# Performance work log

Measured on AMD Instinct MI355X. Metric: run time of the kernel, lower is better.

## Reference

```python
import math
import jax, jax.numpy as jnp
from jax import lax

D_MODEL = 1024
BATCH = 8
SEQ = 2048
DEPTH = 2
DEC_BATCH = 128
DEC_SEQ = 4

D_RNN = D_MODEL
LRU_HEADS = 16
LRU_BLOCK = D_RNN // LRU_HEADS
CONV_W = 4
LRU_C = 8.0
D_S5 = D_MODEL
S5_GROUP = 16
S5_GROUPS = D_S5 // S5_GROUP
S5_STATE = 64
S5_CHUNK = 128
D_FF = int(math.ceil(8 * D_MODEL / 3 / 256)) * 256
DN_ALPHA = (2 * DEPTH) ** 0.25
DN_BETA = (8 * DEPTH) ** -0.25
LN_EPS = 1e-5
N_ADA = 6
SPLITS = [D_RNN, 2 * D_RNN, 2 * D_RNN + D_S5, 2 * D_RNN + D_S5 + D_MODEL]
N_IN = 2 * D_RNN + D_S5 + 2 * D_MODEL


def layer_norm(x, g, b):
    xf = x.astype(jnp.float32)
    mu = xf.mean(-1, keepdims=True)
    var = jnp.square(xf - mu).mean(-1, keepdims=True)
    y = (xf - mu) * lax.rsqrt(var + LN_EPS) * g.astype(jnp.float32) + b.astype(jnp.float32)
    return y.astype(x.dtype)


def causal_conv(u, buf, w, b):
    T = u.shape[1]
    full = jnp.concatenate([buf.astype(u.dtype), u], axis=1)
    y = b + sum(full[:, k:k + T] * w[k] for k in range(CONV_W))
    return y, full[:, -(CONV_W - 1):]


def _lin_op(l, r):
    a1, b1 = l
    a2, b2 = r
    return a1 * a2, a2 * b1 + b2


def _clin_op(l, r):
    a1r, a1i, b1r, b1i = l
    a2r, a2i, b2r, b2i = r
    return (a2r * a1r - a2i * a1i, a2r * a1i + a2i * a1r,
            a2r * b1r - a2i * b1i + b2r, a2r * b1i + a2i * b1r + b2i)


def rg_lru(v, h0, w_gates, b_gates, lam):
    Bn, T, _ = v.shape
    vb = v.reshape(Bn, T, LRU_HEADS, LRU_BLOCK)
    g = jnp.einsum('bthi,ghij->gbthj', vb, w_gates).reshape(2, Bn, T, D_RNN)
    gates = jax.nn.sigmoid(g.astype(jnp.float32) + b_gates.astype(jnp.float32)[:, None, None, :])
    r, i = gates[0], gates[1]
    log_a = -LRU_C * r * jax.nn.softplus(-lam.astype(jnp.float32))
    a = jnp.exp(log_a)
    bterm = jnp.sqrt(-jnp.expm1(2.0 * log_a)) * (i * v.astype(jnp.float32))
    bterm = bterm.at[:, 0].add(a[:, 0] * h0.astype(jnp.float32))
    _, h = lax.associative_scan(_lin_op, (a, bterm), axis=1)
    return h, h[:, -1]


def s5_discretise(a_re, a_im, log_dt, b_re, b_im):
    a_re = a_re.astype(jnp.float32)
    a_im = a_im.astype(jnp.float32)
    b_re = b_re.astype(jnp.float32)
    b_im = b_im.astype(jnp.float32)
    dt = jnp.exp(log_dt.astype(jnp.float32))[:, None]
    mag = jnp.exp(a_re * dt)
    abar_re, abar_im = mag * jnp.cos(a_im * dt), mag * jnp.sin(a_im * dt)
    nr, ni = abar_re - 1.0, abar_im
    den = a_re * a_re + a_im * a_im
    fr = (nr * a_re + ni * a_im) / den
    fi = (ni * a_re - nr * a_im) / den
    bb_re = fr[..., None] * b_re - fi[..., None] * b_im
    bb_im = fr[..., None] * b_im + fi[..., None] * b_re
    return abar_re, abar_im, bb_re, bb_im


def s5_scan(u, h0_re, h0_im, a_re, a_im, bb_re, bb_im, c_re, c_im):
    Bn, T, G, Q = u.shape
    L = math.gcd(T, S5_CHUNK)
    n = T // L
    uc = u.reshape(Bn, n, L, G, Q).swapaxes(0, 1)
    c_re = c_re.astype(jnp.float32)
    c_im = c_im.astype(jnp.float32)

    def body(carry, u_blk):
        hr, hi = carry
        br = jnp.einsum('blgq,gpq->blgp', u_blk, bb_re)
        bi = jnp.einsum('blgq,gpq->blgp', u_blk, bb_im)
        br = br.at[:, 0].add(a_re * hr - a_im * hi)
        bi = bi.at[:, 0].add(a_re * hi + a_im * hr)
        ar = jnp.broadcast_to(a_re, br.shape)
        ai = jnp.broadcast_to(a_im, bi.shape)
        _, _, xr, xi = lax.associative_scan(_clin_op, (ar, ai, br, bi), axis=1)
        y = jnp.einsum('blgp,gqp->blgq', xr, c_re) - jnp.einsum('blgp,gqp->blgq', xi, c_im)
        return (xr[:, -1], xi[:, -1]), y

    (hr, hi), ys = lax.scan(body, (h0_re.astype(jnp.float32), h0_im.astype(jnp.float32)), uc)
    return ys.swapaxes(0, 1).reshape(Bn, T, G, Q), hr, hi


def _layer(x, c, h0, conv0, sr0, si0, w_ada, b_ada, w_in, b_in, w_conv, b_conv,
           w_lru_gates, b_lru_gates, lru_lambda, w_lru_out, s5_a_re, s5_a_im, s5_log_dt,
           s5_b_re, s5_b_im, s5_c_re, s5_c_im, s5_d, w_s5_glu, w_out, ln1_g, ln1_b,
           w_ffn_up, w_ffn_down, ln2_g, ln2_b):
    dt = x.dtype
    Bn, T, _ = x.shape
    ada = (jax.nn.silu(c) @ w_ada + b_ada).reshape(Bn, N_ADA, D_MODEL)[:, :, None, :]
    sh1, sc1, g1, sh2, sc2, g2 = (ada[:, k] for k in range(N_ADA))
    u = x * (1 + sc1) + sh1
    z = u @ w_in + b_in
    z_lru, z_gate, z_s5, m_a, m_b = jnp.split(z, SPLITS, axis=-1)
    v, conv_new = causal_conv(z_lru, conv0, w_conv, b_conv)
    h, h_last = rg_lru(v, h0, w_lru_gates, b_lru_gates, lru_lambda)
    br_a = (h.astype(dt) * jax.nn.gelu(z_gate)) @ w_lru_out
    abr, abi, bbr, bbi = s5_discretise(s5_a_re, s5_a_im, s5_log_dt, s5_b_re, s5_b_im)
    us = z_s5.astype(jnp.float32).reshape(Bn, T, S5_GROUPS, S5_GROUP)
    ys, sr, si = s5_scan(us, sr0, si0, abr, abi, bbr, bbi, s5_c_re, s5_c_im)
    ys = ys.reshape(Bn, T, D_S5) + s5_d.astype(jnp.float32) * z_s5.astype(jnp.float32)
    gl = jax.nn.gelu(ys.astype(dt)) @ w_s5_glu
    br_b = gl[..., :D_MODEL] * jax.nn.sigmoid(gl[..., D_MODEL:])
    mixed = (jax.nn.sigmoid(m_a) * br_a + jax.nn.sigmoid(m_b) * br_b) @ w_out
    x = layer_norm(DN_ALPHA * x + g1 * mixed, ln1_g, ln1_b)
    u2 = x * (1 + sc2) + sh2
    hf = u2 @ w_ffn_up
    f = (jax.nn.silu(hf[..., :D_FF]) * hf[..., D_FF:]) @ w_ffn_down
    x = layer_norm(DN_ALPHA * x + g2 * f, ln2_g, ln2_b)
    return x, h_last.astype(dt), conv_new.astype(dt), sr.astype(dt), si.astype(dt)


def setup_inputs(seed: int = 0) -> dict:
    key = jax.random.key(seed)
    ks = iter(jax.random.split(key, 48))
    nrm = lambda shape, s: jax.random.normal(next(ks), shape, jnp.float32) * s
    d = {}
    d['x_prompt'] = nrm((BATCH, SEQ, D_MODEL), 1.0)
    d['x_sample'] = nrm((DEC_BATCH, DEC_SEQ, D_MODEL), 1.0)
    d['c_prompt'] = nrm((BATCH, D_MODEL), 1.0)
    d['c_sample'] = nrm((DEC_BATCH, D_MODEL), 1.0)
    d['state_lru_h'] = nrm((DEPTH, DEC_BATCH, D_RNN), 0.5)
    d['state_lru_conv'] = nrm((DEPTH, DEC_BATCH, CONV_W - 1, D_RNN), 1.0)
    d['state_s5_re'] = nrm((DEPTH, DEC_BATCH, S5_GROUPS, S5_STATE), 0.1)
    d['state_s5_im'] = nrm((DEPTH, DEC_BATCH, S5_GROUPS, S5_STATE), 0.1)
    d['w_ada'] = nrm((DEPTH, D_MODEL, N_ADA * D_MODEL), D_MODEL ** -0.5)
    d['b_ada'] = nrm((DEPTH, N_ADA * D_MODEL), 0.01)
    d['w_in'] = nrm((DEPTH, D_MODEL, N_IN), D_MODEL ** -0.5)
    d['b_in'] = nrm((DEPTH, N_IN), 0.01)
    d['w_conv'] = nrm((DEPTH, CONV_W, D_RNN), CONV_W ** -0.5)
    d['b_conv'] = nrm((DEPTH, D_RNN), 0.01)
    d['w_lru_gates'] = nrm((DEPTH, 2, LRU_HEADS, LRU_BLOCK, LRU_BLOCK), LRU_BLOCK ** -0.5)
    d['b_lru_gates'] = nrm((DEPTH, 2, D_RNN), 0.01)
    a_pow = jax.random.uniform(next(ks), (DEPTH, D_RNN), jnp.float32, 0.9, 0.999)
    s = a_pow ** (1.0 / LRU_C)
    d['lru_lambda'] = jnp.log(s) - jnp.log1p(-s)
    d['w_lru_out'] = nrm((DEPTH, D_RNN, D_MODEL), D_RNN ** -0.5)
    d['s5_a_re'] = -0.5 + nrm((DEPTH, S5_GROUPS, S5_STATE), 0.01)
    d['s5_a_im'] = jnp.pi * jnp.arange(S5_STATE, dtype=jnp.float32) + nrm((DEPTH, S5_GROUPS, S5_STATE), 0.01)
    d['s5_log_dt'] = jax.random.uniform(next(ks), (DEPTH, S5_GROUPS), jnp.float32, math.log(0.001), math.log(0.1))
    d['s5_b_re'] = nrm((DEPTH, S5_GROUPS, S5_STATE, S5_GROUP), (2 * S5_GROUP) ** -0.5)
    d['s5_b_im'] = nrm((DEPTH, S5_GROUPS, S5_STATE, S5_GROUP), (2 * S5_GROUP) ** -0.5)
    d['s5_c_re'] = nrm((DEPTH, S5_GROUPS, S5_GROUP, S5_STATE), (2 * S5_STATE) ** -0.5)
    d['s5_c_im'] = nrm((DEPTH, S5_GROUPS, S5_GROUP, S5_STATE), (2 * S5_STATE) ** -0.5)
    d['s5_d'] = nrm((DEPTH, D_S5), 1.0)
    d['w_s5_glu'] = nrm((DEPTH, D_S5, 2 * D_MODEL), D_S5 ** -0.5)
    d['w_out'] = nrm((DEPTH, D_MODEL, D_MODEL), D_MODEL ** -0.5 * DN_BETA)
    d['ln1_g'] = 1.0 + nrm((DEPTH, D_MODEL), 0.02)
    d['ln1_b'] = nrm((DEPTH, D_MODEL), 0.01)
    d['w_ffn_up'] = nrm((DEPTH, D_MODEL, 2 * D_FF), D_MODEL ** -0.5)
    d['w_ffn_down'] = nrm((DEPTH, D_FF, D_MODEL), D_FF ** -0.5 * DN_BETA)
    d['ln2_g'] = 1.0 + nrm((DEPTH, D_MODEL), 0.02)
    d['ln2_b'] = nrm((DEPTH, D_MODEL), 0.01)
    return d


def reference(x_prompt, x_sample, c_prompt, c_sample, state_lru_h, state_lru_conv, state_s5_re,
              state_s5_im, w_ada, b_ada, w_in, b_in, w_conv, b_conv, w_lru_gates, b_lru_gates,
              lru_lambda, w_lru_out, s5_a_re, s5_a_im, s5_log_dt, s5_b_re, s5_b_im, s5_c_re,
              s5_c_im, s5_d, w_s5_glu, w_out, ln1_g, ln1_b, w_ffn_up, w_ffn_down, ln2_g, ln2_b):
    dt = x_prompt.dtype
    Bp = x_prompt.shape[0]
    hp0 = jnp.zeros((Bp, D_RNN), dt)
    cp0 = jnp.zeros((Bp, CONV_W - 1, D_RNN), dt)
    sp0 = jnp.zeros((Bp, S5_GROUPS, S5_STATE), dt)
    yp, ys = x_prompt, x_sample
    hp, hs, cvp, cvs, srp, srs, sip, sis = [], [], [], [], [], [], [], []
    for l in range(DEPTH):
        lw = (w_ada[l], b_ada[l], w_in[l], b_in[l], w_conv[l], b_conv[l], w_lru_gates[l],
              b_lru_gates[l], lru_lambda[l], w_lru_out[l], s5_a_re[l], s5_a_im[l], s5_log_dt[l],
              s5_b_re[l], s5_b_im[l], s5_c_re[l], s5_c_im[l], s5_d[l], w_s5_glu[l], w_out[l],
              ln1_g[l], ln1_b[l], w_ffn_up[l], w_ffn_down[l], ln2_g[l], ln2_b[l])
        yp, h1, c1, r1, i1 = _layer(yp, c_prompt, hp0, cp0, sp0, sp0, *lw)
        ys, h2, c2, r2, i2 = _layer(ys, c_sample, state_lru_h[l], state_lru_conv[l],
                                    state_s5_re[l], state_s5_im[l], *lw)
        hp.append(h1); hs.append(h2); cvp.append(c1); cvs.append(c2)
        srp.append(r1); srs.append(r2); sip.append(i1); sis.append(i2)
    return (yp, ys, jnp.stack(hp), jnp.stack(hs), jnp.stack(cvp), jnp.stack(cvs),
            jnp.stack(srp), jnp.stack(srs), jnp.stack(sip), jnp.stack(sis))
```

## Files before the change

### kernel.hip

```cpp
#include <hip/hip_runtime.h>
#include <cstdio>
#include <cstdint>

#define LAS __attribute__((address_space(3)))
#define GAS __attribute__((address_space(1)))
typedef unsigned short bf16;
typedef short bf16x8 __attribute__((ext_vector_type(8)));
typedef float f32x4 __attribute__((ext_vector_type(4)));
typedef float f32x2 __attribute__((ext_vector_type(2)));
typedef unsigned u32x4 __attribute__((ext_vector_type(4)));
typedef unsigned u32x2 __attribute__((ext_vector_type(2)));

#ifndef MK_ONE_LAUNCH
#define MK_ONE_LAUNCH 1
#endif
#ifndef PH_MASK
#define PH_MASK 0xFFF
#endif
#define PH_ON(k) (((PH_MASK) >> (k)) & 1)

constexpr int D = 1024, MP = 16384, MS = 512, M = MP + MS, TSEQ = 2048, NSEQ = 136;
constexpr int NIN = 5120, DFF = 2816, NADA = 6144;
constexpr float DN_ALPHA = 1.4142135623730951f, LN_EPS = 1e-5f;
constexpr int NWAVES = 8;
// ... 484 lines not shown
    float* aux = (float*)(ws + WS_S5AUX);
    const float* are = a->in[I_ARE] + (size_t)l * 4096 + g * 64; const float* aim = a->in[I_AIM] + (size_t)l * 4096 + g * 64;
    const double dt = exp((double)a->in[I_LDT][l * 64 + g]);
    for (int e = tid; e < 1024; e += 512) {
        const int p = e >> 4, q = e & 15;
        const double ar = are[p], ai = aim[p];
        const double mag = exp(ar * dt), th = ai * dt, abr = mag * cos(th), abi = mag * sin(th);
        const double nr = abr - 1.0, ni = abi, den = ar * ar + ai * ai;
        const double fr = (nr * ar + ni * ai) / den, fi = (ni * ar - nr * ai) / den;
        const double br = a->in[I_BRE][((size_t)l * 64 + g) * 1024 + e], bi = a->in[I_BIM][((size_t)l * 64 + g) * 1024 + e];
        const float bbr = (float)(fr * br - fi * bi), bbi = (float)(fr * bi + fi * br);
        Bbr[e] = bbr; Bbi[e] = bbi;
        aux[16384 + (size_t)g * 1024 + e] = bbr; aux[16384 + 65536 + (size_t)g * 1024 + e] = bbi;
        Cr[q * 64 + p] = a->in[I_CRE][((size_t)l * 64 + g) * 1024 + q * 64 + p]; Ci[q * 64 + p] = a->in[I_CIM][((size_t)l * 64 + g) * 1024 + q * 64 + p];
        if (q == 0) {
            double pr = 1.0, pi = 0.0;
            for (int k = 0; k <= 16; ++k) { Apr[k * 64 + p] = (float)pr; Api[k * 64 + p] = (float)pi; const double t = pr * abr - pi * abi; pi = pr * abi + pi * abr; pr = t; }
            aux[g * 64 + p] = (float)abr; aux[4096 + g * 64 + p] = (float)abi;
            aux[8192 + g * 64 + p] = Apr[16 * 64 + p]; aux[12288 + g * 64 + p] = Api[16 * 64 + p];
        }
    }
    __syncthreads();
    for (int e = tid; e < 4096; e += 512) {
        const int k = e >> 8, q = (e >> 4) & 15, qq = e & 15; float s = 0.f;
        for (int p = 0; p < 64; ++p) { const float abr_ = Apr[k * 64 + p] * Bbr[p * 16 + qq] - Api[k * 64 + p] * Bbi[p * 16 + qq], abi_ = Apr[k * 64 + p] * Bbi[p * 16 + qq] + Api[k * 64 + p] * Bbr[p * 16 + qq];
            s += Cr[q * 64 + p] * abr_ - Ci[q * 64 + p] * abi_; }
        Kl[e] = s;
    }
    __syncthreads();
    bf16* tw = (bf16*)(ws + WS_TW) + (size_t)g * 256 * 384;
    for (int ch = tid; ch < 256 * 48; ch += 512) {
        const int n = ch / 48, k0 = (ch % 48) * 8, t = n >> 4, q = n & 15; float v[8];
        if (k0 < 256) { const int s = k0 >> 4, qq0 = k0 & 15;
#pragma unroll
            for (int j = 0; j < 8; ++j) v[j] = (t >= s) ? Kl[((t - s) * 16 + q) * 16 + qq0 + j] : 0.f;
        } else { const int j0 = k0 - 256;
#pragma unroll
            for (int j = 0; j < 8; ++j) { const int jj = j0 + j, p = jj & 63; const float cr = Cr[q * 64 + p], ci = Ci[q * 64 + p], pr = Apr[(t + 1) * 64 + p], pi = Api[(t + 1) * 64 + p];
                v[j] = (jj < 64) ? (cr * pr - ci * pi) : -(cr * pi + ci * pr); } }
        u32x4 o; o.x = cvt_pk_bf16(v[0], v[1]); o.y = cvt_pk_bf16(v[2], v[3]); o.z = cvt_pk_bf16(v[4], v[5]); o.w = cvt_pk_bf16(v[6], v[7]);
        *(u32x4*)(tw + (size_t)n * 384 + k0) = o;
    }
    bf16* wst = (bf16*)(ws + WS_WST) + (size_t)g * 256 * 256;
    for (int ch = tid; ch < 256 * 32; ch += 512) {
        const int n = ch >> 5, k0 = (ch & 31) * 8, s = k0 >> 4, qq0 = k0 & 15, p = n & 63; float v[8];
#pragma unroll
        for (int j = 0; j < 8; ++j) { const float pr = Apr[(15 - s) * 64 + p], pi = Api[(15 - s) * 64 + p], br = Bbr[p * 16 + qq0 + j], bi = Bbi[p * 16 + qq0 + j];
            v[j] = (n < 64) ? (pr * br - pi * bi) : ((n < 128) ? (pr * bi + pi * br) : 0.f); }
        u32x4 o; o.x = cvt_pk_bf16(v[0], v[1]); o.y = cvt_pk_bf16(v[2], v[3]); o.z = cvt_pk_bf16(v[4], v[5]); o.w = cvt_pk_bf16(v[6], v[7]);
        *(u32x4*)(wst + (size_t)n * 256 + k0) = o;
    }
    __syncthreads();
}

__device__ __forceinline__ void row_phase(int mode, const float* src_p, const float* src_s, float* xout, bf16* uout, const float* gam, const float* bet,
                                          const float* ada_sh, const float* ada_sc, bool write_u, int gw, int NGW, int lane) {
    for (int row = gw; row < M; row += NGW) {
        const float* sr = (row < MP ? src_p + (size_t)row * D : src_s + (size_t)(row - MP) * D);
        f32x4 v[4];
#pragma unroll
        for (int j = 0; j < 4; ++j) v[j] = *(const f32x4*)(sr + 4 * lane + 256 * j);
        if (mode == 1) {
            float s = 0.f;
#pragma unroll
            for (int j = 0; j < 4; ++j) s += (v[j][0] + v[j][1]) + (v[j][2] + v[j][3]);
            const float mean = wave_sum(s, lane) * (1.f / D); float s2 = 0.f;
#pragma unroll
            for (int j = 0; j < 4; ++j) { v[j] = v[j] - mean; s2 += (v[j][0] * v[j][0] + v[j][1] * v[j][1]) + (v[j][2] * v[j][2] + v[j][3] * v[j][3]); }
            const float rstd = 1.f / sqrtf(wave_sum(s2, lane) * (1.f / D) + LN_EPS);
#pragma unroll
            for (int j = 0; j < 4; ++j) { const f32x4 gv = *(const f32x4*)(gam + 4 * lane + 256 * j), bv = *(const f32x4*)(bet + 4 * lane + 256 * j);
                v[j] = v[j] * rstd * gv + bv; *(f32x4*)(xout + (size_t)row * D + 4 * lane + 256 * j) = v[j]; }
        }
        if (write_u) {
            const int seq = seq_of_row(row);
#pragma unroll
            for (int j = 0; j < 4; ++j) { const f32x4 sc = *(const f32x4*)(ada_sc + (size_t)seq * 12288 + 4 * lane + 256 * j), sh = *(const f32x4*)(ada_sh + (size_t)seq * 12288 + 4 * lane + 256 * j);
                const f32x4 uu = v[j] * (sc + 1.f) + sh; u32x2 w; w.x = cvt_pk_bf16(uu[0], uu[1]); w.y = cvt_pk_bf16(uu[2], uu[3]);
                *(u32x2*)(uout + (size_t)row * D + 4 * lane + 256 * j) = w; }
        }
    }
}

constexpr int L_ZL = 0, L_VB = 16896, L_AA = 35328, L_BB = 70144, L_PS = 104960, L_BS = 107008, L_HC = 109056;
template <bool PROMPT>
__device__ __forceinline__ void lru_tile(CArgs* a, int l, int tb, int h, const bf16* zl, const bf16* zg, bf16* hg, LAS unsigned char* lds, int tid) {
    const int wave = tid >> 6, lane = tid & 63;
    LAS bf16* ZL = (LAS bf16*)(lds + L_ZL); LAS bf16* VB = (LAS bf16*)(lds + L_VB);
    LAS float* AA = (LAS float*)(lds + L_AA); LAS float* BB = (LAS float*)(lds + L_BB);
    LAS float* PS = (LAS float*)(lds + L_PS); LAS float* BS = (LAS float*)(lds + L_BS); LAS float* HC = (LAS float*)(lds + L_HC);
    const int ch0 = h * 64;
    bf16x8 Bw[8][2];
    {
        const float* wg = a->in[I_WLG] + (size_t)l * 2 * 16 * 4096;
#pragma unroll
        for (int nf = 0; nf < 8; ++nf)
#pragma unroll
            for (int ks = 0; ks < 2; ++ks) { const int n = 16 * nf + (lane & 15), gate = n >> 6, j = n & 63, k0 = 32 * ks + 8 * (lane >> 4);
                const float* p = wg + ((size_t)(gate * 16 + h) * 64 + k0) * 64 + j; u32x4 w;
                w.x = cvt_pk_bf16(p[0], p[64]); w.y = cvt_pk_bf16(p[128], p[192]); w.z = cvt_pk_bf16(p[256], p[320]); w.w = cvt_pk_bf16(p[384], p[448]);
                Bw[nf][ks] = __builtin_bit_cast(bf16x8, w); }
    }
    float bg0[4], bg1[4], nl8[4];
#pragma unroll
    for (int nf = 0; nf < 4; ++nf) { const int c = ch0 + 16 * nf + (lane & 15);
        bg0[nf] = a->in[I_BLG][(size_t)l * 2048 + c]; bg1[nf] = a->in[I_BLG][(size_t)l * 2048 + 1024 + c];
        const float lam = a->in[I_LAM][(size_t)l * 1024 + c]; const float x = -lam;
        const float sp = (x > 0.f ? x : 0.f) + log1pf(__expf(-fabsf(x)));
        nl8[nf] = -8.f * sp; }
    if (tid < 128) HC[tid] = 0.f;
    const int nchunk = PROMPT ? 16 : 1;
    const int rowbase0 = PROMPT ? tb * TSEQ : MP + tb * 128;
    const int sc = tid & 63, ss = tid >> 6;
    float hlast = 0.f;
    for (int ck = 0; ck < nchunk; ++ck) {
        const int rowbase = rowbase0 + ck * 128;
        __syncthreads();
        for (int pc = tid; pc < 131 * 8; pc += 512) { const int r = pc >> 3, c8 = pc & 7; const int row = rowbase - 3 + r;
            u32x4 w = (u32x4){0u, 0u, 0u, 0u};
            const bool ok = PROMPT ? (ck > 0 || r >= 3) : (r >= 3);
            if (ok) w = *(const u32x4*)(zl + (size_t)row * D + ch0 + c8 * 8);
            *(LAS u32x4*)(ZL + r * 64 + c8 * 8) = w; }
        __syncthreads();
        for (int it = tid; it < 1024; it += 512) { const int t = it >> 3, c8 = it & 7, cg = ch0 + c8 * 8;
            float v[8];
            { const f32x4 b0 = *(const f32x4*)(a->in[I_BCONV] + (size_t)l * 1024 + cg), b1 = *(const f32x4*)(a->in[I_BCONV] + (size_t)l * 1024 + cg + 4);
              v[0] = b0[0]; v[1] = b0[1]; v[2] = b0[2]; v[3] = b0[3]; v[4] = b1[0]; v[5] = b1[1]; v[6] = b1[2]; v[7] = b1[3]; }
#pragma unroll
            for (int k = 0; k < 4; ++k) {
                const f32x4 w0 = *(const f32x4*)(a->in[I_WCONV] + ((size_t)l * 4 + k) * 1024 + cg), w1 = *(const f32x4*)(a->in[I_WCONV] + ((size_t)l * 4 + k) * 1024 + cg + 4);
                float x[8];
                bool from_state = false; int idx = 0;
                if (!PROMPT) { idx = (t & 3) + k; from_state = idx < 3; }
                if (from_state) { const int seq = tb * 32 + (t >> 2); const float* sp = a->in[I_SLC] + (((size_t)l * 128 + seq) * 3 + idx) * 1024 + cg;
                    const f32x4 s0 = *(const f32x4*)sp, s1 = *(const f32x4*)(sp + 4); x[0] = s0[0]; x[1] = s0[1]; x[2] = s0[2]; x[3] = s0[3]; x[4] = s1[0]; x[5] = s1[1]; x[6] = s1[2]; x[7] = s1[3]; }
                else { const u32x4 w = *(const LAS u32x4*)(ZL + (t + k) * 64 + c8 * 8);
                    x[0] = bf_lo(w.x); x[1] = bf_hi(w.x); x[2] = bf_lo(w.y); x[3] = bf_hi(w.y); x[4] = bf_lo(w.z); x[5] = bf_hi(w.z); x[6] = bf_lo(w.w); x[7] = bf_hi(w.w); }
                v[0] += w0[0] * x[0]; v[1] += w0[1] * x[1]; v[2] += w0[2] * x[2]; v[3] += w0[3] * x[3]; v[4] += w1[0] * x[4]; v[5] += w1[1] * x[5]; v[6] += w1[2] * x[6]; v[7] += w1[3] * x[7];
            }
            *(LAS f32x4*)(BB + t * 68 + c8 * 8) = (f32x4){v[0], v[1], v[2], v[3]}; *(LAS f32x4*)(BB + t * 68 + c8 * 8 + 4) = (f32x4){v[4], v[5], v[6], v[7]};
            u32x4 o; o.x = cvt_pk_bf16(v[0], v[1]); o.y = cvt_pk_bf16(v[2], v[3]); o.z = cvt_pk_bf16(v[4], v[5]); o.w = cvt_pk_bf16(v[6], v[7]);
            *(LAS u32x4*)(VB + t * 72 + c8 * 8) = o; }
        __syncthreads();
        {
            f32x4 Dg[8];
#pragma unroll
            for (int nf = 0; nf < 8; ++nf) Dg[nf] = (f32x4){0.f, 0.f, 0.f, 0.f};
#pragma unroll
            for (int ks = 0; ks < 2; ++ks) { const bf16x8 af = *(const LAS bf16x8*)(VB + (16 * wave + (lane & 15)) * 72 + 32 * ks + 8 * (lane >> 4));
#pragma unroll
                for (int nf = 0; nf < 8; ++nf) Dg[nf] = __builtin_amdgcn_mfma_f32_16x16x32_bf16(af, Bw[nf][ks], Dg[nf], 0, 0, 0); }
#pragma unroll
            for (int nf = 0; nf < 4; ++nf)
#pragma unroll
                for (int rg = 0; rg < 4; ++rg) { const int t = 16 * wave + 4 * (lane >> 4) + rg, c = 16 * nf + (lane & 15);
                    const float r = sigm(Dg[nf][rg] + bg0[nf]), ig = sigm(Dg[nf + 4][rg] + bg1[nf]);
                    const float la = r * nl8[nf]; const float av = __expf(la); const float m = -expm1f(2.f * la);
                    const float v = BB[t * 68 + c];
                    AA[t * 68 + c] = av; BB[t * 68 + c] = sqrtf(m) * (ig * v); }
        }
        __syncthreads();
        if (PROMPT) {
            float P = 1.f, Bv = 0.f;
#pragma unroll 4
            for (int j = 0; j < 16; ++j) { const int t = 16 * ss + j; const float av = AA[t * 68 + sc], bv = BB[t * 68 + sc]; Bv = av * Bv + bv; P *= av; BB[t * 68 + sc] = Bv; AA[t * 68 + sc] = P; }
            PS[ss * 64 + sc] = P; BS[ss * 64 + sc] = Bv;
            __syncthreads();
            float carry = HC[(ck & 1) * 64 + sc];
            for (int s2 = 0; s2 < ss; ++s2) carry = PS[s2 * 64 + sc] * carry + BS[s2 * 64 + sc];
            if (ss == 7) { hlast = P * carry + Bv; HC[((ck + 1) & 1) * 64 + sc] = hlast; }
#pragma unroll 4
            for (int j = 0; j < 16; ++j) { const int t = 16 * ss + j; const float hv = BB[t * 68 + sc] + AA[t * 68 + sc] * carry;
                const size_t o = (size_t)(rowbase + t) * D + ch0 + sc; hg[o] = f2bf(hv * gelu_t(bf2f(zg[o]))); }
        } else {
            float hv = 0.f;
#pragma unroll 4
            for (int j = 0; j < 16; ++j) { const int t = 16 * ss + j; const int seq = tb * 32 + (t >> 2);
                if ((j & 3) == 0) hv = a->in[I_SLH][((size_t)l * 128 + seq) * 1024 + ch0 + sc];
                hv = AA[t * 68 + sc] * hv + BB[t * 68 + sc];
                const size_t o = (size_t)(rowbase + t) * D + ch0 + sc; hg[o] = f2bf(hv * gelu_t(bf2f(zg[o])));
                if ((j & 3) == 3) a->out[O_HS + ((size_t)l * 128 + seq) * 1024 + ch0 + sc] = hv; }
        }
    }
    if (PROMPT) {
        if (ss == 7) a->out[O_HP + ((size_t)l * 8 + tb) * 1024 + ch0 + sc] = hlast;
        if (tid < 192) { const int k = tid >> 6, c = tid & 63; a->out[O_CP + (((size_t)l * 8 + tb) * 3 + k) * 1024 + ch0 + c] = bf2f(zl[(size_t)(tb * TSEQ + TSEQ - 3 + k) * D + ch0 + c]); }
    } else {
        for (int e = tid; e < 32 * 3 * 64; e += 512) { const int c = e & 63, k = (e >> 6) % 3, sq = e / 192; const int seq = tb * 32 + sq;
            a->out[O_CS + (((size_t)l * 128 + seq) * 3 + k) * 1024 + ch0 + c] = bf2f(zl[(size_t)(MP + seq * 4 + 1 + k) * D + ch0 + c]); }
    }
    __syncthreads();
}

__device__ __forceinline__ void s5_sample_item(CArgs* a, int l, int seq, int g, const bf16* zs5s, bf16* gy, LAS float* xs  , int lane) {
    const float* aux = (const float*)(a->ws + WS_S5AUX);
    const int p = lane;
    const float ar = aux[g * 64 + p], ai = aux[4096 + g * 64 + p];
    float bbr[16], bbi[16];
#pragma unroll
    for (int q4 = 0; q4 < 4; ++q4) { const f32x4 r4 = *(const f32x4*)(aux + 16384 + (size_t)g * 1024 + p * 16 + q4 * 4), i4 = *(const f32x4*)(aux + 16384 + 65536 + (size_t)g * 1024 + p * 16 + q4 * 4);
#pragma unroll
        for (int j = 0; j < 4; ++j) { bbr[q4 * 4 + j] = r4[j]; bbi[q4 * 4 + j] = i4[j]; } }
    float xr = a->in[I_SRE][(((size_t)l * 128 + seq) * 64 + g) * 64 + p], xi = a->in[I_SIM][(((size_t)l * 128 + seq) * 64 + g) * 64 + p];
#pragma unroll
    for (int t = 0; t < 4; ++t) {
        const bf16* up = zs5s + (size_t)(seq * 4 + t) * D + g * 16;
        const u32x4 w0 = *(const u32x4*)up, w1 = *(const u32x4*)(up + 8);
        float uu[16] = {bf_lo(w0.x), bf_hi(w0.x), bf_lo(w0.y), bf_hi(w0.y), bf_lo(w0.z), bf_hi(w0.z), bf_lo(w0.w), bf_hi(w0.w), bf_lo(w1.x), bf_hi(w1.x), bf_lo(w1.y), bf_hi(w1.y), bf_lo(w1.z), bf_hi(w1.z), bf_lo(w1.w), bf_hi(w1.w)};
        float br = 0.f, bi = 0.f;
#pragma unroll
        for (int q = 0; q < 16; ++q) { br += bbr[q] * uu[q]; bi += bbi[q] * uu[q]; }
        const float nr = ar * xr - ai * xi + br, ni = ar * xi + ai * xr + bi; xr = nr; xi = ni;
        xs[(t * 2 + 0) * 64 + p] = xr; xs[(t * 2 + 1) * 64 + p] = xi;
    }
    a->out[O_RS + (((size_t)l * 128 + seq) * 64 + g) * 64 + p] = xr; a->out[O_IS + (((size_t)l * 128 + seq) * 64 + g) * 64 + p] = xi;
    LDS_WAIT(); asm volatile("" ::: "memory");
    const int t = lane >> 4, q = lane & 15;
    const float* cr = a->in[I_CRE] + (((size_t)l * 64 + g) * 16 + q) * 64; const float* ci = a->in[I_CIM] + (((size_t)l * 64 + g) * 16 + q) * 64;
    float y = 0.f;
#pragma unroll 4
    for (int p4 = 0; p4 < 16; ++p4) { const f32x4 c4 = *(const f32x4*)(cr + p4 * 4), d4 = *(const f32x4*)(ci + p4 * 4);
        const f32x4 r4 = *(const LAS f32x4*)(xs + (t * 2 + 0) * 64 + p4 * 4), i4 = *(const LAS f32x4*)(xs + (t * 2 + 1) * 64 + p4 * 4);
        y += (c4[0] * r4[0] + c4[1] * r4[1]) + (c4[2] * r4[2] + c4[3] * r4[3]) - ((d4[0] * i4[0] + d4[1] * i4[1]) + (d4[2] * i4[2] + d4[3] * i4[3])); }
    const float uq = bf2f(zs5s[(size_t)(seq * 4 + t) * D + g * 16 + q]);
    y += a->in[I_SD][(size_t)l * 1024 + g * 16 + q] * uq;
    gy[(size_t)(MP + seq * 4 + t) * D + g * 16 + q] = f2bf(gelu_t(y));
    LDS_WAIT(); asm volatile("" ::: "memory");
}

constexpr int N_PHASES = 3 + 9 * 2;
__device__ __forceinline__ void phase_body(const int ph, LAS unsigned char* lds, const int G, const int bx) {
        int tid = threadIdx.x; asm volatile("" : "+v"(tid));
        CArgs* ap = (CArgs*)__builtin_amdgcn_kernarg_segment_ptr(); asm volatile("" : "+s"(ap));
        unsigned char* ws = ap->ws;
        const int lane = tid & 63, wave = __builtin_amdgcn_readfirstlane(tid >> 6);
        const int gw = bx * NWAVES + wave, NGW = G * NWAVES;
        float* ada = (float*)(ws + WS_ADA);
        bf16* T1 = (bf16*)(ws + WS_T1); bf16* T2 = (bf16*)(ws + WS_T2); bf16* T3 = (bf16*)(ws + WS_T3);
        bf16* ZS = (bf16*)(ws + WS_T4); bf16* MAB = (bf16*)(ws + WS_T5); bf16* ZS5S = (bf16*)(ws + WS_ZS5S); bf16* HF = (bf16*)(ws + WS_HF);
        if (ph == 0) { if constexpr (PH_ON(0)) {
            convert_main(ap, 0, true, lds, gw, NGW, wave, lane);
            bf16* SC = (bf16*)(ws + WS_SC);
            for (int e = bx * 512 + tid; e < 256 * D / 4; e += G * 512) { const int row = e >> 8, c4 = (e & 255) * 4; u32x2 w = (u32x2){0u, 0u};
                if (row < NSEQ) { const f32x4 cv = *(const f32x4*)((row < 8 ? ap->in[I_CP] + (size_t)row * D : ap->in[I_CS] + (size_t)(row - 8) * D) + c4);
                    w.x = cvt_pk_bf16(silu_f(cv[0]), silu_f(cv[1])); w.y = cvt_pk_bf16(silu_f(cv[2]), silu_f(cv[3])); }
                *(u32x2*)(SC + (size_t)row * D + c4) = w; }
            __syncthreads();
            if (bx < 64) s5_tables(ap, 0, bx, lds, tid); }
        } else if (ph == 1) { if constexpr (PH_ON(1)) {
            pg8::Gemm g{D, D, D}; pg8::SchedStd S; S.o.init(1, 48, G, bx); S.A0 = S.A1 = (const char*)(ws + WS_SC); S.asplit = 1 << 30; S.at = 0; S.bt = (size_t)256 * D * 2; S.B0 = (const char*)(ws + WS_WADA);
            EpiAda E{ada, ap->in[I_BADA]};
            pg8::gemm_phase<EpiAda, pg8::SchedStd, false, true>(lds, g, S, E, tid); }
        } else if (ph == 2) { if constexpr (PH_ON(2)) {
            row_phase(0, ap->in[I_XP], ap->in[I_XS], nullptr, T1, nullptr, nullptr, ada + 0 * 1024, ada + 1 * 1024, true, gw, NGW, lane); }
        } else {
            const int l = (ph - 3) / 9, sp = (ph - 3) % 9;
            bf16* Ua = (l & 1) ? T3 : T1;
            bf16* Ub = (l & 1) ? T1 : T3;
            float* PRE = (float*)((l & 1) ? T2 : T1);
            float* adl = ada + (size_t)l * NADA;
            const float* xp = l == 0 ? ap->in[I_XP] : ap->out + O_Y; const float* xs = l == 0 ? ap->in[I_XS] : ap->out + O_Y + (size_t)MP * D;
            float* yo = ap->out + O_Y;
            if (sp == 0) { if constexpr (PH_ON(3)) {
                pg8::Gemm g{D, D, D}; pg8::SchedStd S; S.o.init(66, 20, G, bx); S.A0 = S.A1 = (const char*)Ua; S.asplit = 1 << 30; S.at = (size_t)256 * D * 2; S.bt = (size_t)256 * D * 2; S.B0 = (const char*)(ws + WS_WIN);
                EpiG1 E{T2, Ub, ZS, ZS5S, MAB, ap->in[I_BIN] + (size_t)l * NIN};
                pg8::gemm_phase<EpiG1, pg8::SchedStd, true, true>(lds, g, S, E, tid); }
            } else if (sp == 1) { if constexpr (PH_ON(4)) {
                if (bx < 128) { lru_tile<true>(ap, l, bx >> 4, bx & 15, T2, Ub, Ua, lds, tid); }
                else {
                    const int nb = G - 128, b2 = bx - 128;
                    for (int u0 = b2; u0 < 256; u0 += nb) {
                        pg8::Gemm g{384, 256, 256}; pg8::SchedS5 S{u0, 1, (const char*)ZS, (const char*)(ws + WS_WST), (size_t)256 * 384 * 2, (size_t)256 * 256 * 2};
                        const float* aux = (const float*)(ws + WS_S5AUX);
                        EpiS5A E{ZS, aux + 8192, aux + 12288, ap->out + O_RP + (size_t)l * 8 * 4096, ap->out + O_IP + (size_t)l * 8 * 4096};
                        pg8::gemm_phase<EpiS5A, pg8::SchedS5, false, true>(lds, g, S, E, tid);
                    }
                    asm volatile("" : "+v"(tid));
                    for (int tl = b2; tl < 64; tl += nb) lru_tile<false>(ap, l, tl >> 4, tl & 15, T2, Ub, Ua, lds, tid);
                } }
            } else if (sp == 2) { if constexpr (PH_ON(5)) {
                pg8::Gemm g{384, 384, 384};
                for (int u0 = bx; u0 < 256; u0 += G) {
                    pg8::SchedS5 S{u0, 1, (const char*)ZS, (const char*)(ws + WS_TW), (size_t)256 * 384 * 2, (size_t)256 * 384 * 2};
                    EpiS5B E{ZS, T2, ap->in[I_SD] + (size_t)l * 1024};
                    pg8::gemm_phase<EpiS5B, pg8::SchedS5, false, true>(lds, g, S, E, tid);
                }
                __syncthreads();
                asm volatile("" : "+v"(tid));
                const int lane2 = tid & 63, wave2 = __builtin_amdgcn_readfirstlane(tid >> 6);
                LAS float* xsw = (LAS float*)(lds + wave2 * 2048);
                for (int it = bx * NWAVES + wave2; it < 128 * 64; it += G * NWAVES) s5_sample_item(ap, l, it >> 6, it & 63, ZS5S, T2, xsw, lane2);
                }
            } else if (sp == 3) { if constexpr (PH_ON(6)) {
                pg8::Gemm g{D, D, D}; pg8::SchedStd S; S.o.init(66, 12, G, bx); S.A0 = (const char*)Ua; S.A1 = (const char*)T2; S.asplit = 4; S.at = (size_t)256 * D * 2; S.bt = (size_t)256 * D * 2; S.B0 = (const char*)(ws + WS_W2);
                EpiG2 E{MAB};
                pg8::gemm_phase<EpiG2, pg8::SchedStd, true, true>(lds, g, S, E, tid); }
            } else if (sp == 4) { if constexpr (PH_ON(7)) {
                pg8::Gemm g{2048, 2048, 2048}; pg8::SchedStd S; S.o.init(66, 4, G, bx); S.A0 = S.A1 = (const char*)MAB; S.asplit = 1 << 30; S.at = (size_t)256 * 2048 * 2; S.bt = (size_t)256 * 2048 * 2; S.B0 = (const char*)(ws + WS_WOUT2);
                EpiRes E{xp, xs, adl + 2 * 1024, PRE};
                pg8::gemm_phase<EpiRes, pg8::SchedStd, true, true>(lds, g, S, E, tid); }
            } else if (sp == 5) { if constexpr (PH_ON(8)) {
                row_phase(1, PRE, PRE + (size_t)MP * D, yo, Ub, ap->in[I_LN1G] + (size_t)l * D, ap->in[I_LN1B] + (size_t)l * D, adl + 3 * 1024, adl + 4 * 1024, true, gw, NGW, lane);
                convert_ffn(ap, l, lds, gw, NGW, wave, lane); }
            } else if (sp == 6) { if constexpr (PH_ON(9)) {
                pg8::Gemm g{D, D, D}; pg8::SchedStd S; S.o.init(66, 22, G, bx); S.A0 = S.A1 = (const char*)Ub; S.asplit = 1 << 30; S.at = (size_t)256 * D * 2; S.bt = (size_t)256 * D * 2; S.B0 = (const char*)(ws + WS_WUP);
                EpiG4 E{HF};
                pg8::gemm_phase<EpiG4, pg8::SchedStd, true, true>(lds, g, S, E, tid); }
            } else if (sp == 7) { if constexpr (PH_ON(10)) {
                pg8::Gemm g{DFF, DFF, DFF}; pg8::SchedStd S; S.o.init(66, 4, G, bx); S.A0 = S.A1 = (const char*)HF; S.asplit = 1 << 30; S.at = (size_t)256 * DFF * 2; S.bt = (size_t)256 * DFF * 2; S.B0 = (const char*)(ws + WS_WDN);
                EpiRes E{yo, yo + (size_t)MP * D, adl + 5 * 1024, PRE};
                pg8::gemm_phase<EpiRes, pg8::SchedStd, true, true>(lds, g, S, E, tid); }
            } else { if constexpr (PH_ON(11)) {
                const bool more = (l + 1 < 2);
                row_phase(1, PRE, PRE + (size_t)MP * D, yo, Ub, ap->in[I_LN2G] + (size_t)l * D, ap->in[I_LN2B] + (size_t)l * D, adl + NADA + 0 * 1024, adl + NADA + 1 * 1024, more, gw, NGW, lane);
                if (more) { convert_main(ap, l + 1, false, lds, gw, NGW, wave, lane); __syncthreads(); if (bx < 64) s5_tables(ap, l + 1, bx, lds, tid); } }
            }
        }
}

__global__ void __launch_bounds__(NWAVES * 64, 2) hawk_fwd(Args args) {
    extern __shared__ __attribute__((aligned(16))) unsigned char lds_raw[];
    LAS unsigned char* lds = (LAS unsigned char*)lds_raw;
    volatile LAS unsigned* MISC = (volatile LAS unsigned*)(lds + MISC_OFF);
    const int G = gridDim.x, bx = blockIdx.x;
    for (int u = threadIdx.x; u < (LDS_BYTES - RING_BYTES) / 4; u += NWAVES * 64) ((LAS unsigned*)(lds + RING_BYTES))[u] = 0u;
    __syncthreads();
#if MK_ONE_LAUNCH
    XcdBarrier bar = xcd_barrier_post((unsigned*)(args.ws + WS_CTL) + 1024, MISC + 8);
#define SEAM(k) if ((k) + 1 < hi) xcd_barrier(bar);
#else
    (void)MISC;
#define SEAM(k)
#endif
    const int lo = args.ph_lo, hi = args.ph_hi;
#define RUN(k) if (lo <= (k) && (k) < hi) { phase_body((k), lds, G, bx); SEAM(k) }
    RUN(0) RUN(1) RUN(2)
    RUN(3) RUN(4) RUN(5) RUN(6) RUN(7) RUN(8) RUN(9) RUN(10) RUN(11)
    RUN(12) RUN(13) RUN(14) RUN(15) RUN(16) RUN(17) RUN(18) RUN(19) RUN(20)
#undef RUN
#undef SEAM
}

extern "C" void kernel_launch(void* const* d_in, const int* in_sizes, int n_in, void* d_out, int out_size, void* d_ws, size_t ws_size, hipStream_t stream) {
    static int grid = 0;
    if (grid == 0) {
        if (n_in != 34 || ws_size < WS_END) { fprintf(stderr, "kernel_launch: unexpected n_in %d / ws_size %zu (need %zu)\n", n_in, ws_size, (size_t)WS_END); grid = -1; return; }
        int dev = 0, cus = 0, per_cu = 0;
        (void)hipGetDevice(&dev); (void)hipDeviceGetAttribute(&cus, hipDeviceAttributeMultiprocessorCount, dev);
        if (hipFuncSetAttribute((const void*)hawk_fwd, hipFuncAttributeMaxDynamicSharedMemorySize, LDS_BYTES) != hipSuccess) { fprintf(stderr, "kernel_launch: hipFuncSetAttribute failed\n"); grid = -1; return; }
        if (hipOccupancyMaxActiveBlocksPerMultiprocessor(&per_cu, (const void*)hawk_fwd, NWAVES * 64, LDS_BYTES) != hipSuccess || per_cu < 1) { fprintf(stderr, "kernel_launch: occupancy query says %d\n", per_cu); per_cu = 1; }
        (void)hipGetLastError();
        grid = cus > 0 ? cus : 256;
    }
    if (grid < 0) return;
    (void)hipMemsetAsync((char*)d_ws + WS_CTL, 0, CTL_ZERO_BYTES, stream);
    Args a{};
    for (int i = 0; i < 34; ++i) a.in[i] = (const float*)d_in[i];
    a.out = (float*)d_out; a.ws = (unsigned char*)d_ws;
#if MK_ONE_LAUNCH
    a.ph_lo = 0; a.ph_hi = N_PHASES;
    void* kargs[] = {&a};
    hipError_t e = hipLaunchCooperativeKernel((const void*)hawk_fwd, dim3(grid), dim3(NWAVES * 64), kargs, LDS_BYTES, stream);
    if (e != hipSuccess) fprintf(stderr, "kernel_launch: cooperative launch failed: %s\n", hipGetErrorString(e));
#else
    for (int ph = 0; ph < N_PHASES; ++ph) { a.ph_lo = ph; a.ph_hi = ph + 1; hipLaunchKernelGGL(hawk_fwd, dim3(grid), dim3(NWAVES * 64), LDS_BYTES, stream, a); }
#endif
}
```

Baseline: 2.483 ms.

## Split LRU scan tiles by channel half and prefetch next chunk into registers

The RG-LRU tile now handles 32 channels instead of 64, which doubles the number of prompt tiles to 256. Every block first runs the S5 GEMM work and then the LRU tiles, replacing the earlier fixed split of 128 LRU blocks and the rest on S5. The conv weights are hoisted into registers, and the next chunk's z inputs plus the gate values are prefetched across the loop. The gelu-gated output is written as vectorized 8-wide stores, and expm1 is replaced with a polynomial. The change aims to improve load balance and hide global latency, at the cost of more register pressure and a serial scan that is now 16 segments deep. It also adds a debug macro that repeats a phase.

```diff
diff --git a/kernel.hip b/kernel.hip
--- a/kernel.hip
+++ b/kernel.hip
@@ -590,112 +590,132 @@
     }
 }
 
-constexpr int L_ZL = 0, L_VB = 16896, L_AA = 35328, L_BB = 70144, L_PS = 104960, L_BS = 107008, L_HC = 109056;
+constexpr int L_ZL = 0, L_VB = 16896, L_AA = 35328, L_BB = 53760, L_PS = 72192, L_BS = 74240, L_HC = 76288;
+__device__ __forceinline__ float neg_expm1_2x(float la, float av) {
+    const float x = 2.f * la;
+    float p = 1.f / 720.f; p = p * x + 1.f / 120.f; p = p * x + 1.f / 24.f; p = p * x + 1.f / 6.f; p = p * x + 0.5f; p = p * x + 1.f;
+    return x > -0.25f ? -x * p : 1.f - av * av;
+}
+#define LRU_BAR() do { asm volatile("s_waitcnt lgkmcnt(0)" ::: "memory"); __builtin_amdgcn_s_barrier(); asm volatile("" ::: "memory"); } while (0)
 template <bool PROMPT>
-__device__ __forceinline__ void lru_tile(CArgs* a, int l, int tb, int h, const bf16* zl, const bf16* zg, bf16* hg, LAS unsigned char* lds, int tid) {
+__device__ __forceinline__ void lru_tile(CArgs* a, int l, int tb, int h, int half, const bf16* zl, const bf16* zg, bf16* hg, LAS unsigned char* lds, int tid) {
     const int wave = tid >> 6, lane = tid & 63;
     LAS bf16* ZL = (LAS bf16*)(lds + L_ZL); LAS bf16* VB = (LAS bf16*)(lds + L_VB);
     LAS float* AA = (LAS float*)(lds + L_AA); LAS float* BB = (LAS float*)(lds + L_BB);
     LAS float* PS = (LAS float*)(lds + L_PS); LAS float* BS = (LAS float*)(lds + L_BS); LAS float* HC = (LAS float*)(lds + L_HC);
-    const int ch0 = h * 64;
-    bf16x8 Bw[8][2];
+    const int ch0 = h * 64, cA = ch0 + half * 32;
+    bf16x8 Bw[4][2];
     {
         const float* wg = a->in[I_WLG] + (size_t)l * 2 * 16 * 4096;
 #pragma unroll
-        for (int nf = 0; nf < 8; ++nf)
-#pragma unroll
-            for (int ks = 0; ks < 2; ++ks) { const int n = 16 * nf + (lane & 15), gate = n >> 6, j = n & 63, k0 = 32 * ks + 8 * (lane >> 4);
+        for (int nf = 0; nf < 4; ++nf)
+#pragma unroll
+            for (int ks = 0; ks < 2; ++ks) { const int gate = nf >> 1, j = half * 32 + 16 * (nf & 1) + (lane & 15), k0 = 32 * ks + 8 * (lane >> 4);
                 const float* p = wg + ((size_t)(gate * 16 + h) * 64 + k0) * 64 + j; u32x4 w;
                 w.x = cvt_pk_bf16(p[0], p[64]); w.y = cvt_pk_bf16(p[128], p[192]); w.z = cvt_pk_bf16(p[256], p[320]); w.w = cvt_pk_bf16(p[384], p[448]);
                 Bw[nf][ks] = __builtin_bit_cast(bf16x8, w); }
     }
-    float bg0[4], bg1[4], nl8[4];
-#pragma unroll
-    for (int nf = 0; nf < 4; ++nf) { const int c = ch0 + 16 * nf + (lane & 15);
+    float bg0[2], bg1[2], nl8[2];
+#pragma unroll
+    for (int nf = 0; nf < 2; ++nf) { const int c = cA + 16 * nf + (lane & 15);
         bg0[nf] = a->in[I_BLG][(size_t)l * 2048 + c]; bg1[nf] = a->in[I_BLG][(size_t)l * 2048 + 1024 + c];
-        const float lam = a->in[I_LAM][(size_t)l * 1024 + c]; const float x = -lam;
-        const float sp = (x > 0.f ? x : 0.f) + log1pf(__expf(-fabsf(x)));
-        nl8[nf] = -8.f * sp; }
-    if (tid < 128) HC[tid] = 0.f;
+        const float x = -a->in[I_LAM][(size_t)l * 1024 + c];
+        nl8[nf] = -8.f * ((x > 0.f ? x : 0.f) + log1pf(__expf(-fabsf(x)))); }
+    const int c8 = tid & 7, cg = ch0 + c8 * 8;
+    f32x4 cw[4][2], cb[2];
+#pragma unroll
+    for (int k = 0; k < 4; ++k) { cw[k][0] = *(const f32x4*)(a->in[I_WCONV] + ((size_t)l * 4 + k) * 1024 + cg); cw[k][1] = *(const f32x4*)(a->in[I_WCONV] + ((size_t)l * 4 + k) * 1024 + cg + 4); }
+    cb[0] = *(const f32x4*)(a->in[I_BCONV] + (size_t)l * 1024 + cg); cb[1] = *(const f32x4*)(a->in[I_BCONV] + (size_t)l * 1024 + cg + 4);
+    if (tid < 64) HC[tid] = 0.f;
     const int nchunk = PROMPT ? 16 : 1;
     const int rowbase0 = PROMPT ? tb * TSEQ : MP + tb * 128;
-    const int sc = tid & 63, ss = tid >> 6;
+    const int sc = tid & 31, ss = tid >> 5;
+    const int ot = tid >> 2, opc = tid & 3;
     float hlast = 0.f;
+    u32x4 zq[3], zgq;
+#define LRU_PREFETCH(ck_) do { const int rb_ = rowbase0 + (ck_) * 128; \
+        _Pragma("unroll") for (int i_ = 0; i_ < 3; ++i_) { const int pc_ = tid + 512 * i_, r_ = pc_ >> 3, c_ = pc_ & 7; zq[i_] = (u32x4){0u, 0u, 0u, 0u}; \
+            const bool ok_ = (pc_ < 131 * 8) && (PROMPT ? ((ck_) > 0 || r_ >= 3) : (r_ >= 3)); \
+            if (ok_) zq[i_] = *(const u32x4*)(zl + (size_t)(rb_ - 3 + r_) * D + ch0 + c_ * 8); } \
+        zgq = *(const u32x4*)(zg + (size_t)(rb_ + ot) * D + cA + opc * 8); } while (0)
+    LRU_PREFETCH(0);
     for (int ck = 0; ck < nchunk; ++ck) {
         const int rowbase = rowbase0 + ck * 128;
-        __syncthreads();
-        for (int pc = tid; pc < 131 * 8; pc += 512) { const int r = pc >> 3, c8 = pc & 7; const int row = rowbase - 3 + r;
-            u32x4 w = (u32x4){0u, 0u, 0u, 0u};
-            const bool ok = PROMPT ? (ck > 0 || r >= 3) : (r >= 3);
-            if (ok) w = *(const u32x4*)(zl + (size_t)row * D + ch0 + c8 * 8);
-            *(LAS u32x4*)(ZL + r * 64 + c8 * 8) = w; }
-        __syncthreads();
-        for (int it = tid; it < 1024; it += 512) { const int t = it >> 3, c8 = it & 7, cg = ch0 + c8 * 8;
-            float v[8];
-            { const f32x4 b0 = *(const f32x4*)(a->in[I_BCONV] + (size_t)l * 1024 + cg), b1 = *(const f32x4*)(a->in[I_BCONV] + (size_t)l * 1024 + cg + 4);
-              v[0] = b0[0]; v[1] = b0[1]; v[2] = b0[2]; v[3] = b0[3]; v[4] = b1[0]; v[5] = b1[1]; v[6] = b1[2]; v[7] = b1[3]; }
+        LRU_BAR();
+#pragma unroll
+        for (int i = 0; i < 3; ++i) { const int pc = tid + 512 * i; if (pc < 131 * 8) *(LAS u32x4*)(ZL + (pc >> 3) * 64 + (pc & 7) * 8) = zq[i]; }
+        const u32x4 zgc = zgq;
+        if (ck + 1 < nchunk) LRU_PREFETCH(ck + 1);
+        LRU_BAR();
+#pragma unroll
+        for (int i2 = 0; i2 < 2; ++i2) { const int t = (tid >> 3) + 64 * i2;
+            f32x4 v0 = cb[0], v1 = cb[1];
 #pragma unroll
             for (int k = 0; k < 4; ++k) {
-                const f32x4 w0 = *(const f32x4*)(a->in[I_WCONV] + ((size_t)l * 4 + k) * 1024 + cg), w1 = *(const f32x4*)(a->in[I_WCONV] + ((size_t)l * 4 + k) * 1024 + cg + 4);
-                float x[8];
+                f32x4 x0, x1;
                 bool from_state = false; int idx = 0;
                 if (!PROMPT) { idx = (t & 3) + k; from_state = idx < 3; }
-                if (from_state) { const int seq = tb * 32 + (t >> 2); const float* sp = a->in[I_SLC] + (((size_t)l * 128 + seq) * 3 + idx) * 1024 + cg;
-                    const f32x4 s0 = *(const f32x4*)sp, s1 = *(const f32x4*)(sp + 4); x[0] = s0[0]; x[1] = s0[1]; x[2] = s0[2]; x[3] = s0[3]; x[4] = s1[0]; x[5] = s1[1]; x[6] = s1[2]; x[7] = s1[3]; }
+                if (from_state) { const int seq = tb * 32 + (t >> 2); const float* sp = a->in[I_SLC] + (((size_t)l * 128 + seq) * 3 + idx) * 1024 + cg; x0 = *(const f32x4*)sp; x1 = *(const f32x4*)(sp + 4); }
                 else { const u32x4 w = *(const LAS u32x4*)(ZL + (t + k) * 64 + c8 * 8);
-                    x[0] = bf_lo(w.x); x[1] = bf_hi(w.x); x[2] = bf_lo(w.y); x[3] = bf_hi(w.y); x[4] = bf_lo(w.z); x[5] = bf_hi(w.z); x[6] = bf_lo(w.w); x[7] = bf_hi(w.w); }
-                v[0] += w0[0] * x[0]; v[1] += w0[1] * x[1]; v[2] += w0[2] * x[2]; v[3] += w0[3] * x[3]; v[4] += w1[0] * x[4]; v[5] += w1[1] * x[5]; v[6] += w1[2] * x[6]; v[7] += w1[3] * x[7];
+                    x0 = (f32x4){bf_lo(w.x), bf_hi(w.x), bf_lo(w.y), bf_hi(w.y)}; x1 = (f32x4){bf_lo(w.z), bf_hi(w.z), bf_lo(w.w), bf_hi(w.w)}; }
+                v0 += cw[k][0] * x0; v1 += cw[k][1] * x1;
             }
-            *(LAS f32x4*)(BB + t * 68 + c8 * 8) = (f32x4){v[0], v[1], v[2], v[3]}; *(LAS f32x4*)(BB + t * 68 + c8 * 8 + 4) = (f32x4){v[4], v[5], v[6], v[7]};
-            u32x4 o; o.x = cvt_pk_bf16(v[0], v[1]); o.y = cvt_pk_bf16(v[2], v[3]); o.z = cvt_pk_bf16(v[4], v[5]); o.w = cvt_pk_bf16(v[6], v[7]);
-            *(LAS u32x4*)(VB + t * 72 + c8 * 8) = o; }
-        __syncthreads();
+            if ((c8 >> 2) == half) { *(LAS f32x4*)(BB + t * 36 + (c8 & 3) * 8) = v0; *(LAS f32x4*)(BB + t * 36 + (c8 & 3) * 8 + 4) = v1; }
+            *(LAS u32x4*)(VB + t * 72 + c8 * 8) = pack8(v0, v1); }
+        LRU_BAR();
         {
-            f32x4 Dg[8];
-#pragma unroll
-            for (int nf = 0; nf < 8; ++nf) Dg[nf] = (f32x4){0.f, 0.f, 0.f, 0.f};
+            f32x4 Dg[4];
+#pragma unroll
+            for (int nf = 0; nf < 4; ++nf) Dg[nf] = (f32x4){0.f, 0.f, 0.f, 0.f};
 #pragma unroll
             for (int ks = 0; ks < 2; ++ks) { const bf16x8 af = *(const LAS bf16x8*)(VB + (16 * wave + (lane & 15)) * 72 + 32 * ks + 8 * (lane >> 4));
 #pragma unroll
-                for (int nf = 0; nf < 8; ++nf) Dg[nf] = __builtin_amdgcn_mfma_f32_16x16x32_bf16(af, Bw[nf][ks], Dg[nf], 0, 0, 0); }
-#pragma unroll
-            for (int nf = 0; nf < 4; ++nf)
+                for (int nf = 0; nf < 4; ++nf) Dg[nf] = __builtin_amdgcn_mfma_f32_16x16x32_bf16(af, Bw[nf][ks], Dg[nf], 0, 0, 0); }
+#pragma unroll
+            for (int nf = 0; nf < 2; ++nf)
 #pragma unroll
                 for (int rg = 0; rg < 4; ++rg) { const int t = 16 * wave + 4 * (lane >> 4) + rg, c = 16 * nf + (lane & 15);
-                    const float r = sigm(Dg[nf][rg] + bg0[nf]), ig = sigm(Dg[nf + 4][rg] + bg1[nf]);
-                    const float la = r * nl8[nf]; const float av = __expf(la); const float m = -expm1f(2.f * la);
-                    const float v = BB[t * 68 + c];
-                    AA[t * 68 + c] = av; BB[t * 68 + c] = sqrtf(m) * (ig * v); }
+                    const float r = sigm(Dg[nf][rg] + bg0[nf]), ig = sigm(Dg[nf + 2][rg] + bg1[nf]);
+                    const float la = r * nl8[nf]; const float av = __expf(la); const float m = neg_expm1_2x(la, av);
+                    const float v = BB[t * 36 + c];
+                    AA[t * 36 + c] = av; BB[t * 36 + c] = __builtin_amdgcn_sqrtf(m) * (ig * v); }
         }
-        __syncthreads();
+        LRU_BAR();
         if (PROMPT) {
             float P = 1.f, Bv = 0.f;
-#pragma unroll 4
-            for (int j = 0; j < 16; ++j) { const int t = 16 * ss + j; const float av = AA[t * 68 + sc], bv = BB[t * 68 + sc]; Bv = av * Bv + bv; P *= av; BB[t * 68 + sc] = Bv; AA[t * 68 + sc] = P; }
-            PS[ss * 64 + sc] = P; BS[ss * 64 + sc] = Bv;
-            __syncthreads();
-            float carry = HC[(ck & 1) * 64 + sc];
-            for (int s2 = 0; s2 < ss; ++s2) carry = PS[s2 * 64 + sc] * carry + BS[s2 * 64 + sc];
-            if (ss == 7) { hlast = P * carry + Bv; HC[((ck + 1) & 1) * 64 + sc] = hlast; }
-#pragma unroll 4
-            for (int j = 0; j < 16; ++j) { const int t = 16 * ss + j; const float hv = BB[t * 68 + sc] + AA[t * 68 + sc] * carry;
-                const size_t o = (size_t)(rowbase + t) * D + ch0 + sc; hg[o] = f2bf(hv * gelu_t(bf2f(zg[o]))); }
+#pragma unroll
+            for (int j = 0; j < 8; ++j) { const int t = 8 * ss + j; const float av = AA[t * 36 + sc], bv = BB[t * 36 + sc]; Bv = av * Bv + bv; P *= av; BB[t * 36 + sc] = Bv; AA[t * 36 + sc] = P; }
+            PS[ss * 32 + sc] = P; BS[ss * 32 + sc] = Bv;
+            LRU_BAR();
+            float carry = HC[(ck & 1) * 32 + sc];
+            for (int s2 = 0; s2 < ss; ++s2) carry = PS[s2 * 32 + sc] * carry + BS[s2 * 32 + sc];
+            if (ss == 15) { hlast = P * carry + Bv; HC[((ck + 1) & 1) * 32 + sc] = hlast; }
+#pragma unroll
+            for (int j = 0; j < 8; ++j) { const int t = 8 * ss + j; BB[t * 36 + sc] += AA[t * 36 + sc] * carry; }
         } else {
             float hv = 0.f;
-#pragma unroll 4
-            for (int j = 0; j < 16; ++j) { const int t = 16 * ss + j; const int seq = tb * 32 + (t >> 2);
-                if ((j & 3) == 0) hv = a->in[I_SLH][((size_t)l * 128 + seq) * 1024 + ch0 + sc];
-                hv = AA[t * 68 + sc] * hv + BB[t * 68 + sc];
-                const size_t o = (size_t)(rowbase + t) * D + ch0 + sc; hg[o] = f2bf(hv * gelu_t(bf2f(zg[o])));
-                if ((j & 3) == 3) a->out[O_HS + ((size_t)l * 128 + seq) * 1024 + ch0 + sc] = hv; }
+#pragma unroll
+            for (int j = 0; j < 8; ++j) { const int t = 8 * ss + j; const int seq = tb * 32 + (t >> 2);
+                if ((j & 3) == 0) hv = a->in[I_SLH][((size_t)l * 128 + seq) * 1024 + cA + sc];
+                hv = AA[t * 36 + sc] * hv + BB[t * 36 + sc]; BB[t * 36 + sc] = hv;
+                if ((j & 3) == 3) a->out[O_HS + ((size_t)l * 128 + seq) * 1024 + cA + sc] = hv; }
         }
-    }
+        LRU_BAR();
+        {
+            const f32x4 h0 = *(const LAS f32x4*)(BB + ot * 36 + opc * 8), h1 = *(const LAS f32x4*)(BB + ot * 36 + opc * 8 + 4);
+            f32x4 o0, o1;
+            o0[0] = h0[0] * gelu_t(bf_lo(zgc.x)); o0[1] = h0[1] * gelu_t(bf_hi(zgc.x)); o0[2] = h0[2] * gelu_t(bf_lo(zgc.y)); o0[3] = h0[3] * gelu_t(bf_hi(zgc.y));
+            o1[0] = h1[0] * gelu_t(bf_lo(zgc.z)); o1[1] = h1[1] * gelu_t(bf_hi(zgc.z)); o1[2] = h1[2] * gelu_t(bf_lo(zgc.w)); o1[3] = h1[3] * gelu_t(bf_hi(zgc.w));
+            *(u32x4*)(hg + (size_t)(rowbase + ot) * D + cA + opc * 8) = pack8(o0, o1);
+        }
+    }
+#undef LRU_PREFETCH
     if (PROMPT) {
-        if (ss == 7) a->out[O_HP + ((size_t)l * 8 + tb) * 1024 + ch0 + sc] = hlast;
-        if (tid < 192) { const int k = tid >> 6, c = tid & 63; a->out[O_CP + (((size_t)l * 8 + tb) * 3 + k) * 1024 + ch0 + c] = bf2f(zl[(size_t)(tb * TSEQ + TSEQ - 3 + k) * D + ch0 + c]); }
+        if (ss == 15) a->out[O_HP + ((size_t)l * 8 + tb) * 1024 + cA + sc] = hlast;
+        if (tid < 96) { const int k = tid >> 5, c = tid & 31; a->out[O_CP + (((size_t)l * 8 + tb) * 3 + k) * 1024 + cA + c] = bf2f(zl[(size_t)(tb * TSEQ + TSEQ - 3 + k) * D + cA + c]); }
     } else {
-        for (int e = tid; e < 32 * 3 * 64; e += 512) { const int c = e & 63, k = (e >> 6) % 3, sq = e / 192; const int seq = tb * 32 + sq;
-            a->out[O_CS + (((size_t)l * 128 + seq) * 3 + k) * 1024 + ch0 + c] = bf2f(zl[(size_t)(MP + seq * 4 + 1 + k) * D + ch0 + c]); }
+        for (int e = tid; e < 32 * 3 * 32; e += 512) { const int c = e & 31, k = (e >> 5) % 3, sq = e / 96; const int seq = tb * 32 + sq;
+            a->out[O_CS + (((size_t)l * 128 + seq) * 3 + k) * 1024 + cA + c] = bf2f(zl[(size_t)(MP + seq * 4 + 1 + k) * D + cA + c]); }
     }
     __syncthreads();
 }
@@ -774,18 +794,20 @@
                 EpiG1 E{T2, Ub, ZS, ZS5S, MAB, ap->in[I_BIN] + (size_t)l * NIN};
                 pg8::gemm_phase<EpiG1, pg8::SchedStd, true, true>(lds, g, S, E, tid); }
             } else if (sp == 1) { if constexpr (PH_ON(4)) {
-                if (bx < 128) { lru_tile<true>(ap, l, bx >> 4, bx & 15, T2, Ub, Ua, lds, tid); }
-                else {
-                    const int nb = G - 128, b2 = bx - 128;
-                    for (int u0 = b2; u0 < 256; u0 += nb) {
-                        pg8::Gemm g{384, 256, 256}; pg8::SchedS5 S{u0, 1, (const char*)ZS, (const char*)(ws + WS_WST), (size_t)256 * 384 * 2, (size_t)256 * 256 * 2};
-                        const float* aux = (const float*)(ws + WS_S5AUX);
+                {
+                    pg8::Gemm g{384, 256, 256};
+                    const float* aux = (const float*)(ws + WS_S5AUX);
+                    for (int u0 = bx; u0 < 256; u0 += G) {
+                        pg8::SchedS5 S{u0, 1, (const char*)ZS, (const char*)(ws + WS_WST), (size_t)256 * 384 * 2, (size_t)256 * 256 * 2};
                         EpiS5A E{ZS, aux + 8192, aux + 12288, ap->out + O_RP + (size_t)l * 8 * 4096, ap->out + O_IP + (size_t)l * 8 * 4096};
                         pg8::gemm_phase<EpiS5A, pg8::SchedS5, false, true>(lds, g, S, E, tid);
                     }
-                    asm volatile("" : "+v"(tid));
-                    for (int tl = b2; tl < 64; tl += nb) lru_tile<false>(ap, l, tl >> 4, tl & 15, T2, Ub, Ua, lds, tid);
-                } }
+                }
+                asm volatile("" : "+v"(tid));
+                for (int tl = bx; tl < 256; tl += G) lru_tile<true>(ap, l, tl >> 5, (tl >> 1) & 15, tl & 1, T2, Ub, Ua, lds, tid);
+                asm volatile("" : "+v"(tid));
+                for (int tl = bx; tl < 128; tl += G) lru_tile<false>(ap, l, tl >> 5, (tl >> 1) & 15, tl & 1, T2, Ub, Ua, lds, tid);
+                }
             } else if (sp == 2) { if constexpr (PH_ON(5)) {
                 pg8::Gemm g{384, 384, 384};
                 for (int u0 = bx; u0 < 256; u0 += G) {
@@ -841,11 +863,16 @@
 #define SEAM(k)
 #endif
     const int lo = args.ph_lo, hi = args.ph_hi;
-#define RUN(k) if (lo <= (k) && (k) < hi) { phase_body((k), lds, G, bx); SEAM(k) }
+#ifndef EXP_REP
+#define EXP_REP(k) 0
+#endif
+#define RUN1(k) if (lo <= (k) && (k) < hi) { phase_body((k), lds, G, bx); SEAM(k) }
+#define RUN(k) RUN1(k) if (EXP_REP(k)) { RUN1(k) }
     RUN(0) RUN(1) RUN(2)
     RUN(3) RUN(4) RUN(5) RUN(6) RUN(7) RUN(8) RUN(9) RUN(10) RUN(11)
     RUN(12) RUN(13) RUN(14) RUN(15) RUN(16) RUN(17) RUN(18) RUN(19) RUN(20)
 #undef RUN
+#undef RUN1
 #undef SEAM
 }
 
```

New measurement: 2.278 ms. 8.3% less time.
